# Kernel tuning notes

Measured on AMD Instinct MI355X. Metric: run time of the kernel, lower is better.

The kernel has to match this reference:

```python
import math
import jax, jax.numpy as jnp
from jax import lax


D_MODEL = 1024
BATCH = 2
SEQ = 16384
DEPTH = 1
DEC_BATCH = 4
DEC_SEQ = 8192

QK_DIM = 64
V_DIM = 2 * QK_DIM
N_HEADS = D_MODEL // V_DIM
ATTN_WIDTH = N_HEADS * V_DIM
Q_WIDTH = N_HEADS * 2 * QK_DIM
ROT_DIM = QK_DIM // 4
ROPE_THETA = 500000.0
Q_BLOCK = 128
SSM_GROUP_SIZE = 16
SSM_WIDTH = D_MODEL // 2
SSM_GROUPS = SSM_WIDTH // SSM_GROUP_SIZE
SSM_STATE = 64
LOG_STEP_MIN = math.log(1e-3)
LOG_STEP_MAX = math.log(1e-1)
N_BRANCH = 2
IN_WIDTH = 2 * Q_WIDTH + ATTN_WIDTH + SSM_WIDTH + N_BRANCH * D_MODEL
SPLITS = (Q_WIDTH, 2 * Q_WIDTH, 2 * Q_WIDTH + ATTN_WIDTH, 2 * Q_WIDTH + ATTN_WIDTH + SSM_WIDTH)
D_FF = 4 * D_MODEL
N_MOD = 6
EPS = 1e-6


def rmsnorm(x, g):
    xf = x.astype(jnp.float32)
    y = xf * lax.rsqrt(jnp.mean(xf * xf, axis=-1, keepdims=True) + EPS) * g.astype(jnp.float32)
    return y.astype(x.dtype)


def rope_tables(L):
    pos = jnp.arange(L, dtype=jnp.float32)
    inv_freq = ROPE_THETA ** (-jnp.arange(0, ROT_DIM, 2, dtype=jnp.float32) / ROT_DIM)
    ang = pos[:, None] * inv_freq[None, :]
    return jnp.cos(ang)[None, :, None, None, :], jnp.sin(ang)[None, :, None, None, :]


def partial_rope(t, cos, sin):
    half = ROT_DIM // 2
    x1 = t[..., :half].astype(jnp.float32)
    x2 = t[..., half:ROT_DIM].astype(jnp.float32)
    rot = jnp.concatenate([x1 * cos - x2 * sin, x2 * cos + x1 * sin], axis=-1).astype(t.dtype)
    return jnp.concatenate([rot, t[..., ROT_DIM:]], axis=-1)


def diff_attention(q, k, v, lam, g_head, lam_init):
    Bn, L = q.shape[0], q.shape[1]
    nb = L // Q_BLOCK
    qb = (q * (QK_DIM ** -0.5)).reshape(Bn, nb, Q_BLOCK, N_HEADS, 2, QK_DIM).transpose(1, 0, 2, 3, 4, 5)

    def block(qblk):
        s = jnp.einsum('bqhmd,bkhmd->bhmqk', qblk, k, preferred_element_type=jnp.float32)
        p = jax.nn.softmax(s, axis=-1)
        a = p[:, :, 0] - lam * p[:, :, 1]
        return jnp.einsum('bhqk,bkhe->bqhe', a.astype(v.dtype), v)

    o = lax.map(block, qb)
    o = o.transpose(1, 0, 2, 3, 4).reshape(Bn, L, N_HEADS, V_DIM)
    o = rmsnorm(o, g_head) * (1.0 - lam_init)
    return o.reshape(Bn, L, ATTN_WIDTH)


def zoh(lam_re, lam_im, log_step, b_re, b_im):
    lam_re = lam_re.astype(jnp.float32)
    lam_im = lam_im.astype(jnp.float32)
    step = jnp.exp(log_step.astype(jnp.float32))[:, None]
    er = jnp.exp(lam_re * step)
    ar = er * jnp.cos(lam_im * step)
    ai = er * jnp.sin(lam_im * step)
    den = lam_re * lam_re + lam_im * lam_im
    nr = ar - 1.0
    cr = ((nr * lam_re + ai * lam_im) / den)[..., None]
    ci = ((ai * lam_re - nr * lam_im) / den)[..., None]
    b_re = b_re.astype(jnp.float32)
    b_im = b_im.astype(jnp.float32)
    return ar, ai, cr * b_re - ci * b_im, cr * b_im + ci * b_re


def complex_scan_op(e1, e2):
    a1r, a1i, b1r, b1i = e1
    a2r, a2i, b2r, b2i = e2
    return (a2r * a1r - a2i * a1i,
            a2r * a1i + a2i * a1r,
            a2r * b1r - a2i * b1i + b2r,
            a2r * b1i + a2i * b1r + b2i)


def s5_scan(u, lam_re, lam_im, log_step, b_re, b_im, c_re, c_im, reverse):
    ar, ai, bbr, bbi = zoh(lam_re, lam_im, log_step, b_re, b_im)
    bu_r = jnp.einsum('blgp,gnp->blgn', u, bbr)
    bu_i = jnp.einsum('blgp,gnp->blgn', u, bbi)
    a_r = jnp.broadcast_to(ar, bu_r.shape)
    a_i = jnp.broadcast_to(ai, bu_i.shape)
    _, _, sr, si = lax.associative_scan(complex_scan_op, (a_r, a_i, bu_r, bu_i), reverse=reverse, axis=1)
    return (jnp.einsum('blgn,gpn->blgp', sr, c_re.astype(jnp.float32))
            - jnp.einsum('blgn,gpn->blgp', si, c_im.astype(jnp.float32)))


def s5_branch(u, p):
    Bn, L, _ = u.shape
    uf = u.astype(jnp.float32).reshape(Bn, L, SSM_GROUPS, SSM_GROUP_SIZE)
    y_f = s5_scan(uf, p['ssm_lam_re_f'], p['ssm_lam_im_f'], p['ssm_log_step_f'], p['ssm_b_re'], p['ssm_b_im'],
                  p['ssm_c_re_f'], p['ssm_c_im_f'], False)
    y_b = s5_scan(uf, p['ssm_lam_re_b'], p['ssm_lam_im_b'], p['ssm_log_step_b'], p['ssm_b_re'], p['ssm_b_im'],
                  p['ssm_c_re_b'], p['ssm_c_im_b'], True)
    y = (y_f + y_b + uf * p['ssm_d'].astype(jnp.float32)).reshape(Bn, L, SSM_WIDTH)
    yg = jax.nn.gelu(y)
    out = yg * jax.nn.sigmoid(yg @ p['w_glu'].astype(jnp.float32) + p['b_glu'].astype(jnp.float32))
    return out.astype(u.dtype)


def mixer(h, p, lam_init):
    Bn, L, _ = h.shape
    z = h @ p['w_in']
    q, k, v, u, gates = jnp.split(z, SPLITS, axis=-1)
    cos, sin = rope_tables(L)
    q = partial_rope(q.reshape(Bn, L, N_HEADS, 2, QK_DIM), cos, sin)
    k = partial_rope(k.reshape(Bn, L, N_HEADS, 2, QK_DIM), cos, sin)
    v = v.reshape(Bn, L, N_HEADS, V_DIM)
    f32 = jnp.float32
    lam = (jnp.exp(jnp.sum(p['lam_q1'].astype(f32) * p['lam_k1'].astype(f32)))
           - jnp.exp(jnp.sum(p['lam_q2'].astype(f32) * p['lam_k2'].astype(f32))) + lam_init)
    attn = diff_attention(q, k, v, lam, p['g_head'], lam_init)
    ssm = s5_branch(u, p)
    g_a, g_s = jnp.split(jax.nn.sigmoid(gates.astype(f32)).astype(h.dtype), N_BRANCH, axis=-1)
    merged = g_a * (attn @ p['w_proj_attn']) + g_s * (ssm @ p['w_proj_ssm'])
    return merged @ p['w_out']


def encoder_layer(x, c, p, lam_init):
    mod = jax.nn.silu(c) @ p['w_ada'] + p['b_ada']
    sh1, sc1, gt1, sh2, sc2, gt2 = [m[:, None, :] for m in jnp.split(mod, N_MOD, axis=-1)]
    h = rmsnorm(x, p['g_pre_mix']) * (1 + sc1) + sh1
    x = x + gt1 * rmsnorm(mixer(h, p, lam_init), p['g_post_mix'])
    h = rmsnorm(x, p['g_pre_ffn']) * (1 + sc2) + sh2
    f = jnp.square(jax.nn.relu(h @ p['w_ff1'])) @ p['w_ff2']
    return x + gt2 * rmsnorm(f, p['g_post_ffn'])


def setup_inputs(seed: int = 0) -> dict:
    key = jax.random.key(seed)
    ks = iter(jax.random.split(key, 48))
    f32 = jnp.float32

    def nrm(shape, scale):
        return jax.random.normal(next(ks), shape, f32) * scale

    Ld, G, N, P = DEPTH, SSM_GROUPS, SSM_STATE, SSM_GROUP_SIZE
    n_idx = jnp.arange(N, dtype=f32)

    def lam_re():
        return -0.5 + nrm((Ld, G, N), 0.01)

    def lam_im():
        return math.pi * n_idx + nrm((Ld, G, N), 0.01)

    def log_step():
        return jax.random.uniform(next(ks), (Ld, G), f32, LOG_STEP_MIN, LOG_STEP_MAX)

    return {
        'x_prompt': nrm((BATCH, SEQ, D_MODEL), 1.0),
        'x_sample': nrm((DEC_BATCH, DEC_SEQ, D_MODEL), 1.0),
        'c_prompt': nrm((BATCH, D_MODEL), 1.0),
        'c_sample': nrm((DEC_BATCH, D_MODEL), 1.0),
        'w_ada': nrm((Ld, D_MODEL, N_MOD * D_MODEL), D_MODEL ** -0.5),
        'b_ada': nrm((Ld, N_MOD * D_MODEL), 0.02),
        'g_pre_mix': 1.0 + nrm((Ld, D_MODEL), 0.02),
        'g_post_mix': 1.0 + nrm((Ld, D_MODEL), 0.02),
        'g_pre_ffn': 1.0 + nrm((Ld, D_MODEL), 0.02),
        'g_post_ffn': 1.0 + nrm((Ld, D_MODEL), 0.02),
        'w_in': nrm((Ld, D_MODEL, IN_WIDTH), D_MODEL ** -0.5),
        'lam_q1': nrm((Ld, QK_DIM), 0.1),
        'lam_k1': nrm((Ld, QK_DIM), 0.1),
        'lam_q2': nrm((Ld, QK_DIM), 0.1),
        'lam_k2': nrm((Ld, QK_DIM), 0.1),
        'g_head': 1.0 + nrm((Ld, V_DIM), 0.02),
        'ssm_lam_re_f': lam_re(),
        'ssm_lam_im_f': lam_im(),
        'ssm_log_step_f': log_step(),
        'ssm_c_re_f': nrm((Ld, G, P, N), (2 * N) ** -0.5),
        'ssm_c_im_f': nrm((Ld, G, P, N), (2 * N) ** -0.5),
        'ssm_lam_re_b': lam_re(),
        'ssm_lam_im_b': lam_im(),
        'ssm_log_step_b': log_step(),
        'ssm_c_re_b': nrm((Ld, G, P, N), (2 * N) ** -0.5),
        'ssm_c_im_b': nrm((Ld, G, P, N), (2 * N) ** -0.5),
        'ssm_b_re': nrm((Ld, G, N, P), (2 * P) ** -0.5),
        'ssm_b_im': nrm((Ld, G, N, P), (2 * P) ** -0.5),
        'ssm_d': nrm((Ld, G, P), 1.0),
        'w_glu': nrm((Ld, SSM_WIDTH, SSM_WIDTH), SSM_WIDTH ** -0.5),
        'b_glu': nrm((Ld, SSM_WIDTH), 0.02),
        'w_proj_attn': nrm((Ld, ATTN_WIDTH, D_MODEL), ATTN_WIDTH ** -0.5),
        'w_proj_ssm': nrm((Ld, SSM_WIDTH, D_MODEL), SSM_WIDTH ** -0.5),
        'w_out': nrm((Ld, D_MODEL, D_MODEL), D_MODEL ** -0.5),
        'w_ff1': nrm((Ld, D_MODEL, D_FF), D_MODEL ** -0.5),
        'w_ff2': nrm((Ld, D_FF, D_MODEL), D_FF ** -0.5),
    }


def reference(x_prompt, x_sample, c_prompt, c_sample, w_ada, b_ada, g_pre_mix, g_post_mix, g_pre_ffn, g_post_ffn,
              w_in, lam_q1, lam_k1, lam_q2, lam_k2, g_head,
              ssm_lam_re_f, ssm_lam_im_f, ssm_log_step_f, ssm_c_re_f, ssm_c_im_f,
              ssm_lam_re_b, ssm_lam_im_b, ssm_log_step_b, ssm_c_re_b, ssm_c_im_b,
              ssm_b_re, ssm_b_im, ssm_d, w_glu, b_glu, w_proj_attn, w_proj_ssm, w_out, w_ff1, w_ff2):
    y_prompt = x_prompt
    y_sample = x_sample
    for l in range(DEPTH):
        p = dict(w_ada=w_ada[l], b_ada=b_ada[l], g_pre_mix=g_pre_mix[l], g_post_mix=g_post_mix[l],
                 g_pre_ffn=g_pre_ffn[l], g_post_ffn=g_post_ffn[l], w_in=w_in[l],
                 lam_q1=lam_q1[l], lam_k1=lam_k1[l], lam_q2=lam_q2[l], lam_k2=lam_k2[l], g_head=g_head[l],
                 ssm_lam_re_f=ssm_lam_re_f[l], ssm_lam_im_f=ssm_lam_im_f[l], ssm_log_step_f=ssm_log_step_f[l],
                 ssm_c_re_f=ssm_c_re_f[l], ssm_c_im_f=ssm_c_im_f[l],
                 ssm_lam_re_b=ssm_lam_re_b[l], ssm_lam_im_b=ssm_lam_im_b[l], ssm_log_step_b=ssm_log_step_b[l],
                 ssm_c_re_b=ssm_c_re_b[l], ssm_c_im_b=ssm_c_im_b[l],
                 ssm_b_re=ssm_b_re[l], ssm_b_im=ssm_b_im[l], ssm_d=ssm_d[l], w_glu=w_glu[l], b_glu=b_glu[l],
                 w_proj_attn=w_proj_attn[l], w_proj_ssm=w_proj_ssm[l], w_out=w_out[l],
                 w_ff1=w_ff1[l], w_ff2=w_ff2[l])
        lam_init = 0.8 - 0.6 * math.exp(-0.3 * l)
        y_prompt = encoder_layer(y_prompt, c_prompt, p, lam_init)
        y_sample = encoder_layer(y_sample, c_sample, p, lam_init)
    return (y_prompt, y_sample)
```

## Files before the change

kernel.hip:

```cpp
#include <hip/hip_runtime.h>
#include <hip/hip_cooperative_groups.h>
#include <cstdint>
#include <cstdio>
namespace cg = cooperative_groups;

#define DI __device__ __forceinline__
typedef unsigned short bf16_t;
typedef short bf16x8 __attribute__((ext_vector_type(8)));
typedef short s16x4 __attribute__((ext_vector_type(4)));
typedef float f32x16 __attribute__((ext_vector_type(16)));
typedef __bf16 bf2_t __attribute__((ext_vector_type(2)));
typedef float f2_t __attribute__((ext_vector_type(2)));
#define MFMA32(a, b, c) __builtin_amdgcn_mfma_f32_32x32x16_bf16((a), (b), (c), 0, 0, 0)
#define LDS3 __attribute__((address_space(3)))

constexpr int NT = 512;
constexpr int D = 1024, DFF = 4096, INW = 5632;
constexpr int HALF_TOK = 32768;
constexpr int TCH = 32;
constexpr int NCH = HALF_TOK / TCH;

constexpr size_t SZ_WIN = (size_t)INW * D * 2, SZ_WPA = (size_t)D * D * 2, SZ_WPS = (size_t)D * 512 * 2, SZ_WGLU = 512 * 512 * 2,
                 SZ_WOUT = (size_t)D * D * 2, SZ_WFF = (size_t)D * DFF * 2, SZ_WEND = (size_t)32 * 256 * 512 * 2,
                 SZ_WTOEP = (size_t)32 * 512 * 768 * 2, SZ_KTAB = (size_t)32 * 2 * 32 * 256 * 4, SZ_MOD = 6 * 6144 * 4,
                 SZ_ROPE = (size_t)16384 * 8 * 2 * 4;
constexpr size_t OFF_WIN = 0, OFF_WPA = OFF_WIN + SZ_WIN, OFF_WPS = OFF_WPA + SZ_WPA, OFF_WGLU = OFF_WPS + SZ_WPS,
                 OFF_WOUT = OFF_WGLU + SZ_WGLU, OFF_WFF1 = OFF_WOUT + SZ_WOUT, OFF_WFF2 = OFF_WFF1 + SZ_WFF,
                 OFF_WEND = OFF_WFF2 + SZ_WFF, OFF_WTOEP = OFF_WEND + SZ_WEND, OFF_KTAB = OFF_WTOEP + SZ_WTOEP,
                 OFF_MOD = OFF_KTAB + SZ_KTAB, OFF_ROPE = OFF_MOD + SZ_MOD, OFF_SCAL = OFF_ROPE + SZ_ROPE,
                 OFF_KMAX = OFF_SCAL + 256, OFF_H1 = OFF_SCAL + 1024;
constexpr size_t SZ_TOK1K = (size_t)HALF_TOK * 1024 * 2;
constexpr size_t OFF_Q = OFF_H1 + SZ_TOK1K, OFF_K = OFF_Q + SZ_TOK1K, OFF_V = OFF_K + SZ_TOK1K, OFF_U = OFF_V + SZ_TOK1K,
                 OFF_GATES = OFF_U + SZ_TOK1K / 2, WS_END = OFF_GATES + 2 * SZ_TOK1K;
constexpr size_t OFF_S = OFF_H1, OFF_XIN = OFF_H1 + (size_t)NCH * 32 * 256 * 4;
static_assert(OFF_XIN + (size_t)NCH * 32 * 256 * 2 <= OFF_Q, "h1 region overflow");
static_assert(WS_END <= (size_t)512 * 1024 * 1024, "workspace too large");
static_assert((size_t)HALF_TOK * DFF * 2 <= WS_END - OFF_Q, "act does not fit");
static_assert(OFF_H1 % 256 == 0, "align");

struct Params {
  const float* x[2];
  const float* c[2];
  const float *w_ada, *b_ada, *g_pre_mix, *g_post_mix, *g_pre_ffn, *g_post_ffn, *w_in, *lam_q1, *lam_k1, *lam_q2, *lam_k2, *g_head;
  const float *lam_re[2], *lam_im[2], *log_step[2], *c_re[2], *c_im[2];
  const float *b_re, *b_im, *ssm_d, *w_glu, *b_glu, *w_pa, *w_ps, *w_out, *w_ff1, *w_ff2;
  float* out;
  char* ws;
};

DI int tidx() { int t = threadIdx.x; asm volatile("" : "+v"(t)); return t; }
DI int bidx() { int b = blockIdx.x; asm volatile("" : "+s"(b)); return b; }
DI unsigned pack_bf16(float a, float b) { f2_t v = {a, b}; bf2_t r = __builtin_convertvector(v, bf2_t); return __builtin_bit_cast(unsigned, r); }
DI float bf_lo(unsigned u) { return __uint_as_float(u << 16); }
DI float bf_hi(unsigned u) { return __uint_as_float(u & 0xffff0000u); }
DI float fast_exp(float x) { return __builtin_amdgcn_exp2f(x * 1.44269504089f); }
DI float sigmoidf_(float z) { return 1.0f / (1.0f + fast_exp(-z)); }
DI float gelu_tanh(float y) {
  const float z = 0.7978845608028654f * (y + 0.044715f * y * y * y);
  const float e = fast_exp(2.0f * z);
  const float th = 1.0f - 2.0f / (e + 1.0f);
  return 0.5f * y * (1.0f + th);
}
DI float xhalf_max(float v) {
  const auto r = __builtin_amdgcn_permlane32_swap(__float_as_uint(v), __float_as_uint(v), false, false);
  return fmaxf(__uint_as_float(r[0]), __uint_as_float(r[1]));
}
DI float xhalf_sum(float v) {
  const auto r = __builtin_amdgcn_permlane32_swap(__float_as_uint(v), __float_as_uint(v), false, false);
  return __uint_as_float(r[0]) + __uint_as_float(r[1]);
}
DI float wave_sum(float v) {
#pragma unroll
  for (int o = 32; o >= 1; o >>= 1) v += __shfl_xor(v, o);
  return v;
}

constexpr int RS_G = 144;
constexpr int G_STAGE = (256 + 256) * RS_G;
constexpr int LDS_BYTES = 151552;
static_assert(2 * G_STAGE <= LDS_BYTES, "lds");
typedef f32x16 acc_t[2][4];

#define G_RAW_BARRIER() do { asm volatile("s_waitcnt lgkmcnt(0)" ::: "memory"); __builtin_amdgcn_s_barrier(); } while (0)
constexpr int GD_STAGE = 65536;
static_assert(2 * GD_STAGE <= LDS_BYTES, "lds");
template <class XF>
DI void gemm_main(acc_t& acc, const XF& xf, const bf16_t* __restrict__ W, int ldw, int nk, char* lds) {
  const int tid = tidx(), lane = tid & 63, wave = __builtin_amdgcn_readfirstlane(tid >> 6);
  const int lq = lane & 31, hi = lane >> 5, wt = wave & 1, wn = wave >> 1;
  const int drow = wave * 8 + (lane >> 3), dcp = lane & 7;
  auto dma_step = [&](int kt, int stage) {
// ... 622 lines not shown
    const int mt = 16 * (w_ & 7) + (r_ & 1) * 8 + (w_ >> 5), nt = (w_ >> 3) & 3;
    acc8_t acc; zero_acc8(acc);
    asm volatile("s_waitcnt vmcnt(0)" ::: "memory");
    gemm_main8(acc, (const bf16_t*)(p.ws + OFF_WPA) + (size_t)nt * 256 * 1024, 1024, at + (size_t)mt * 256 * 1024, 1024, 16, lds);
    epi8_iter(acc, [&](int t, int n, float a, float b, float c, float d) {
      const size_t tok = (size_t)mt * 256 + t;
      const int nn = nt * 256 + n;
      const uint2 ga = *(const uint2*)(gates + tok * 2048 + nn);
      store_bf4(mg + tok * 1024 + nn, bf_lo(ga.x) * a, bf_hi(ga.x) * b, bf_lo(ga.y) * c, bf_hi(ga.y) * d);
    });
    zero_acc8(acc);
    asm volatile("s_waitcnt vmcnt(0)" ::: "memory");
    gemm_main8(acc, (const bf16_t*)(p.ws + OFF_WPS) + (size_t)nt * 256 * 512, 512, so + (size_t)mt * 256 * 512, 512, 8, lds);
    epi8_iter(acc, [&](int t, int n, float a, float b, float c, float d) {
      const size_t tok = (size_t)mt * 256 + t;
      const int nn = nt * 256 + n;
      const uint2 gs = *(const uint2*)(gates + tok * 2048 + 1024 + nn);
      const uint2 pa = *(const uint2*)(mg + tok * 1024 + nn);
      store_bf4(mg + tok * 1024 + nn, bf_lo(pa.x) + bf_lo(gs.x) * a, bf_hi(pa.x) + bf_hi(gs.x) * b, bf_lo(pa.y) + bf_lo(gs.y) * c,
                bf_hi(pa.y) + bf_hi(gs.y) * d);
    });
  }
}

DI void phase_gemm_in(const Params& p, int hf, char* lds) {
  const bf16_t* h1 = (const bf16_t*)(p.ws + OFF_H1);
  const bf16_t* W = (const bf16_t*)(p.ws + OFF_WIN);
  const float2* rope = (const float2*)(p.ws + OFF_ROPE);
  const int lmask = (hf == 0 ? 16384 : 8192) - 1;
  constexpr int NTN = INW / 256;
  __syncthreads();
  for (int it = bidx(); it < 128 * NTN; it += gridDim.x) {
    const int mt = it / NTN, nt = it % NTN;
    acc8_t acc;
#pragma unroll
    for (int a = 0; a < 2; ++a)
#pragma unroll
      for (int b = 0; b < 2; ++b)
#pragma unroll
        for (int m = 0; m < 4; ++m)
#pragma unroll
          for (int q = 0; q < 2; ++q) acc[a][b][m][q] = f32x4v{0.f, 0.f, 0.f, 0.f};
    asm volatile("s_waitcnt vmcnt(0)" ::: "memory");
    gemm_main8(acc, W + (size_t)nt * 256 * 1024, 1024, h1 + (size_t)mt * 256 * 1024, 1024, 16, lds);
    const int lane = tidx() & 63, wid = tidx() >> 6, wr = wid >> 2, wc = wid & 3, fr = lane & 15, fq = lane >> 4;
    const int m0 = mt * 256;
#define EPI8(F)                                                                                                        \
  _Pragma("unroll") for (int ai = 0; ai < 2; ++ai) _Pragma("unroll") for (int bj = 0; bj < 2; ++bj)                    \
    _Pragma("unroll") for (int m = 0; m < 4; ++m) _Pragma("unroll") for (int q = 0; q < 2; ++q)                        \
      F(m0 + bj * 128 + wc * 32 + q * 16 + fr, ai * 128 + wr * 64 + m * 16 + fq * 4, acc[ai][bj][m][q][0],            \
        acc[ai][bj][m][q][1], acc[ai][bj][m][q][2], acc[ai][bj][m][q][3]);
    if (nt < 8) {
      const bool isq = nt < 4;
      bf16_t* dst = (bf16_t*)(p.ws + (isq ? OFF_Q : OFF_K)) + (nt & 3) * 256;
      const float qs = isq ? 0.125f * 1.44269504089f : 1.0f;
#pragma unroll
      for (int bj = 0; bj < 2; ++bj)
#pragma unroll
        for (int q = 0; q < 2; ++q) {
          const int pos = (m0 + bj * 128 + wc * 32 + q * 16 + fr) & lmask;
#pragma unroll
          for (int j = 0; j < 4; ++j) {
            const float2 cs = rope[pos * 8 + (fq & 1) * 4 + j];
#pragma unroll
            for (int ai = 0; ai < 2; ++ai) {
              const float v = acc[ai][bj][0][q][j];
              const float pv = __shfl_xor(v, 32);
              acc[ai][bj][0][q][j] = (fq < 2) ? v * cs.x - pv * cs.y : v * cs.x + pv * cs.y;
            }
          }
        }
      if (!isq) {
#pragma unroll
        for (int ai = 0; ai < 2; ++ai) {
          float kn2 = 0.f;
#pragma unroll
          for (int bj = 0; bj < 2; ++bj)
#pragma unroll
            for (int q = 0; q < 2; ++q) {
              float ss = 0.f;
#pragma unroll
              for (int m = 0; m < 4; ++m)
#pragma unroll
                for (int j = 0; j < 4; ++j) ss += acc[ai][bj][m][q][j] * acc[ai][bj][m][q][j];
              ss += __shfl_xor(ss, 16);
              ss += __shfl_xor(ss, 32);
              kn2 = fmaxf(kn2, ss);
            }
#pragma unroll
          for (int o = 8; o >= 1; o >>= 1) kn2 = fmaxf(kn2, __shfl_xor(kn2, o));
          if (lane == 0) {
            const int bb = m0 >> (hf == 0 ? 14 : 13), hd = (nt & 3) * 2 + ai;
            atomicMax((unsigned*)(p.ws + OFF_KMAX) + (bb * 8 + hd) * 2 + wr, __float_as_uint(kn2));
          }
        }
      }
#define ST_QK(t, n, a, b, c, d) store_bf4(dst + (size_t)(t) * 1024 + (n), (a) * qs, (b) * qs, (c) * qs, (d) * qs)
      EPI8(ST_QK)
#undef ST_QK
    } else if (nt < 12) {
      bf16_t* dst = (bf16_t*)(p.ws + OFF_V) + (nt - 8) * 256;
#define ST_V(t, n, a, b, c, d) store_bf4(dst + (size_t)(t) * 1024 + (n), a, b, c, d)
      EPI8(ST_V)
#undef ST_V
    } else if (nt < 14) {
      bf16_t* dst = (bf16_t*)(p.ws + OFF_U) + (nt - 12) * 256;
#define ST_U(t, n, a, b, c, d) store_bf4(dst + (size_t)(t) * 512 + (n), a, b, c, d)
      EPI8(ST_U)
#undef ST_U
    } else {
      bf16_t* dst = (bf16_t*)(p.ws + OFF_GATES) + (nt - 14) * 256;
#define ST_G(t, n, a, b, c, d) store_bf4(dst + (size_t)(t) * 2048 + (n), sigmoidf_(a), sigmoidf_(b), sigmoidf_(c), sigmoidf_(d))
      EPI8(ST_G)
#undef ST_G
    }
#undef EPI8
  }
}

template <bool RELU2>
DI void phase_gemm_plain(const bf16_t* X, int K, const bf16_t* W, int N, bf16_t* out, char* lds) {
  const int ntn = N / 256;
  __syncthreads();
  for (int it = bidx(); it < 128 * ntn; it += gridDim.x) {
    int mt = it / ntn, nt = it % ntn;
    if (ntn == 4) {
      const int r = it >> 8, w = it & 255, x = w & 7, slot = w >> 3;
      mt = 16 * x + (r & 1) * 8 + (slot >> 2); nt = slot & 3;
    }
    acc8_t acc;
#pragma unroll
    for (int a = 0; a < 2; ++a)
#pragma unroll
      for (int b = 0; b < 2; ++b)
#pragma unroll
        for (int m = 0; m < 4; ++m)
#pragma unroll
          for (int q = 0; q < 2; ++q) acc[a][b][m][q] = f32x4v{0.f, 0.f, 0.f, 0.f};
    asm volatile("s_waitcnt vmcnt(0)" ::: "memory");
    gemm_main8(acc, W + (size_t)nt * 256 * K, K, X + (size_t)mt * 256 * K, K, K / 64, lds);
    const int lane = tidx() & 63, wid = tidx() >> 6, wr = wid >> 2, wc = wid & 3, fr = lane & 15, fq = lane >> 4;
#pragma unroll
    for (int ai = 0; ai < 2; ++ai)
#pragma unroll
      for (int bj = 0; bj < 2; ++bj)
#pragma unroll
        for (int m = 0; m < 4; ++m)
#pragma unroll
          for (int q = 0; q < 2; ++q) {
            float a = acc[ai][bj][m][q][0], b = acc[ai][bj][m][q][1], c = acc[ai][bj][m][q][2], d = acc[ai][bj][m][q][3];
            if (RELU2) { a = fmaxf(a, 0.f); a *= a; b = fmaxf(b, 0.f); b *= b; c = fmaxf(c, 0.f); c *= c; d = fmaxf(d, 0.f); d *= d; }
            const int tok = mt * 256 + bj * 128 + wc * 32 + q * 16 + fr, n = nt * 256 + ai * 128 + wr * 64 + m * 16 + fq * 4;
            store_bf4(out + (size_t)tok * N + n, a, b, c, d);
          }
  }
}

constexpr int A_KB = 64 * 256, A_STAGE = 2 * A_KB, A_NST = 4;
static_assert(A_NST * A_STAGE <= LDS_BYTES && 65536 <= LDS_BYTES, "lds");
#define RAW_BARRIER() do { asm volatile("s_waitcnt lgkmcnt(0)" ::: "memory"); __builtin_amdgcn_s_barrier(); } while (0)

#define MFMA16(a, b, c) __builtin_amdgcn_mfma_f32_16x16x32_bf16((a), (b), (c), 0, 0, 0)
DI void attn_item(const Params& p, int L, int b, int h, int qblk, float lam, char* lds) {
  const int tid = tidx(), lane = tid & 63, wave = __builtin_amdgcn_readfirstlane(tid >> 6);
  const int fr = lane & 15, fq = lane >> 4, rg = wave & 3, m = wave >> 2;
  bf16_t* qg = (bf16_t*)(p.ws + OFF_Q);
  const bf16_t* kg = (const bf16_t*)(p.ws + OFF_K) + (size_t)b * L * 1024 + h * 128;
  const bf16_t* vg = (const bf16_t*)(p.ws + OFF_V) + (size_t)b * L * 1024 + h * 128;
  const size_t tok0 = (size_t)b * L + (size_t)qblk * 128;
  bf16x8 qf[2][2];
#pragma unroll
  for (int qb = 0; qb < 2; ++qb)
#pragma unroll
    for (int kd = 0; kd < 2; ++kd)
      qf[qb][kd] = *(const bf16x8*)(qg + (tok0 + rg * 32 + qb * 16 + fr) * 1024 + h * 128 + m * 64 + kd * 32 + fq * 8);
  const float kmx2 = ((const float*)(p.ws + OFF_KMAX))[(b * 8 + h) * 2 + m];
  f32x4v sv[2];
#pragma unroll
  for (int qb = 0; qb < 2; ++qb) {
    float q2 = 0.f;
#pragma unroll
    for (int kd = 0; kd < 2; ++kd)
#pragma unroll
      for (int j = 0; j < 8; ++j) { const float v = __uint_as_float((unsigned)(unsigned short)qf[qb][kd][j] << 16); q2 += v * v; }
    q2 += __shfl_xor(q2, 16); q2 += __shfl_xor(q2, 32);
    const float si = -(sqrtf(q2 * kmx2) * 1.02f + 0.125f);
    sv[qb] = f32x4v{si, si, si, si};
  }
  f32x4v oacc[8][2];
#pragma unroll
  for (int e = 0; e < 8; ++e)
#pragma unroll
    for (int q = 0; q < 2; ++q) oacc[e][q] = f32x4v{0.f, 0.f, 0.f, 0.f};
  float lsum0 = 0.f, lsum1 = 0.f;
  const int nkt = L / 64;
  const int drow = wave * 8 + (lane >> 4), dcp = lane & 15;
  const int gk0 = drow * 1024 + ((dcp ^ (drow & 15)) * 8), gk1 = (drow + 4) * 1024 + ((dcp ^ ((drow + 4) & 15)) * 8);
  const int gv0 = drow * 1024 + ((dcp ^ ((drow & 7) << 1)) * 8), gv1 = (drow + 4) * 1024 + ((dcp ^ (((drow + 4) & 7) << 1)) * 8);
  auto dma_tile = [&](int j) {
    char* st = lds + (j & 3) * A_STAGE + wave * 8 * 256;
    const bf16_t* kt = kg + (size_t)min(j + 1, nkt - 1) * 64 * 1024;
    const bf16_t* vt = vg + (size_t)j * 64 * 1024;
    __builtin_amdgcn_global_load_lds((const unsigned*)(kt + gk0), (LDS3 unsigned*)(st), 16, 0, 0);
    __builtin_amdgcn_global_load_lds((const unsigned*)(kt + gk1), (LDS3 unsigned*)(st + 4 * 256), 16, 0, 0);
    __builtin_amdgcn_global_load_lds((const unsigned*)(vt + gv0), (LDS3 unsigned*)(st + A_KB), 16, 0, 0);
    __builtin_amdgcn_global_load_lds((const unsigned*)(vt + gv1), (LDS3 unsigned*)(st + A_KB + 4 * 256), 16, 0, 0);
  };
  __syncthreads();
  __builtin_amdgcn_global_load_lds((const unsigned*)(kg + gk0), (LDS3 unsigned*)(lds + 3 * A_STAGE + wave * 8 * 256), 16, 0, 0);
  __builtin_amdgcn_global_load_lds((const unsigned*)(kg + gk1), (LDS3 unsigned*)(lds + 3 * A_STAGE + wave * 8 * 256 + 4 * 256), 16, 0, 0);
  dma_tile(0); dma_tile(1); dma_tile(2);
  LDS3 char* const l3 = (LDS3 char*)lds;
  int kro[2], vro[4];
#pragma unroll
  for (int kd = 0; kd < 2; ++kd) kro[kd] = fr * 256 + (((m * 8 + kd * 4 + fq) ^ fr) * 16);
  {
    const int tq = fr >> 2, tp = fr & 3, xs = (((fq & 1) * 4 + tq) << 1);
#pragma unroll
    for (int eb = 0; eb < 4; ++eb) vro[eb] = A_KB + (fq * 4 + tq) * 256 + ((((eb * 2 + (tp >> 1)) ^ xs)) * 16) + (tp & 1) * 8;
  }
#define SB() __builtin_amdgcn_sched_barrier(0)
#define TRR(dst, addr, imm) asm volatile("ds_read_b64_tr_b16 %0, %1 offset:%2" : "=&v"(dst) : "v"(addr), "n"(imm))
#define RVG(g, ks, ebq)                                                                                               \
  {                                                                                                                   \
    int va0 = (int)lds_addr0 + so + (vro[0] ^ ((ebq) * 128)), va1 = (int)lds_addr0 + so + (vro[1] ^ ((ebq) * 128));   \
    int va2 = (int)lds_addr0 + so + (vro[2] ^ ((ebq) * 128)), va3 = (int)lds_addr0 + so + (vro[3] ^ ((ebq) * 128));   \
    TRR(vlo[g][0], va0, (ks) * 8192); TRR(vhi[g][0], va0, (ks) * 8192 + 4096);                                        \
    TRR(vlo[g][1], va1, (ks) * 8192); TRR(vhi[g][1], va1, (ks) * 8192 + 4096);                                        \
    TRR(vlo[g][2], va2, (ks) * 8192); TRR(vhi[g][2], va2, (ks) * 8192 + 4096);                                        \
    TRR(vlo[g][3], va3, (ks) * 8192); TRR(vhi[g][3], va3, (ks) * 8192 + 4096);                                        \
  }
#define WAITV(n, g)                                                                                                   \
  asm volatile("s_waitcnt lgkmcnt(" #n ")"                                                                            \
               : "+v"(vlo[g][0]), "+v"(vhi[g][0]), "+v"(vlo[g][1]), "+v"(vhi[g][1]), "+v"(vlo[g][2]), "+v"(vhi[g][2]),  \
                 "+v"(vlo[g][3]), "+v"(vhi[g][3]));
#define MVQ(g, ks, ebq, e0)                                                                                           \
  _Pragma("unroll") for (int e = (e0); e < (e0) + 2; ++e) {                                                           \
    const bf16x8 vf = __builtin_shufflevector(vlo[g][e], vhi[g][e], 0, 1, 2, 3, 4, 5, 6, 7);                          \
    oacc[(ebq) * 4 + e][0] = MFMA16(vf, pf[ks][0], oacc[(ebq) * 4 + e][0]);                                            \
    oacc[(ebq) * 4 + e][1] = MFMA16(vf, pf[ks][1], oacc[(ebq) * 4 + e][1]);                                            \
  }
  const unsigned lds_addr0 = (unsigned)(size_t)lds;
#define RKB(dst, kb) dst[0] = *(const LDS3 bf16x8*)(l3 + kad[0] + (kb) * 4096); dst[1] = *(const LDS3 bf16x8*)(l3 + kad[1] + (kb) * 4096);
#define QK4(src, kb)                                                                                                  \
  nx[kb][0] = MFMA16(src[0], qf[0][0], sv[0]); nx[kb][1] = MFMA16(src[0], qf[1][0], sv[1]);                            \
  nx[kb][0] = MFMA16(src[1], qf[0][1], nx[kb][0]); nx[kb][1] = MFMA16(src[1], qf[1][1], nx[kb][1]);
#define EXP4T(tile, psum) _Pragma("unroll") for (int j = 0; j < 4; ++j) { tile[j] = __builtin_amdgcn_exp2f(tile[j]); psum += tile[j]; }
#define PACKP(dst, t0, t1)                                                                                            \
  {                                                                                                                   \
    uint4 u;                                                                                                          \
    u.x = pack_bf16(t0[0], t0[1]); u.y = pack_bf16(t0[2], t0[3]); u.z = pack_bf16(t1[0], t1[1]); u.w = pack_bf16(t1[2], t1[3]); \
    dst = __builtin_bit_cast(bf16x8, u);                                                                              \
  }
  typedef f32x4v stile_t[4][2];
  stile_t sA, sB;
  asm volatile("s_waitcnt vmcnt(0)" ::: "memory");
  RAW_BARRIER();
#pragma unroll
  for (int kb = 0; kb < 4; ++kb) {
    const bf16x8 k0 = *(const LDS3 bf16x8*)(l3 + 3 * A_STAGE + kro[0] + kb * 4096);
    const bf16x8 k1 = *(const LDS3 bf16x8*)(l3 + 3 * A_STAGE + kro[1] + kb * 4096);
    sA[kb][0] = MFMA16(k0, qf[0][0], sv[0]); sA[kb][1] = MFMA16(k0, qf[1][0], sv[1]);
    sA[kb][0] = MFMA16(k1, qf[0][1], sA[kb][0]); sA[kb][1] = MFMA16(k1, qf[1][1], sA[kb][1]);
  }
  auto step = [&](int t, stile_t& cx, stile_t& nx) {
    if (t + 2 < nkt) asm volatile("s_waitcnt vmcnt(8)" ::: "memory");
    else if (t + 1 < nkt) asm volatile("s_waitcnt vmcnt(4)" ::: "memory");
    else asm volatile("s_waitcnt vmcnt(0)" ::: "memory");
    RAW_BARRIER();
    const int so = (t & 3) * A_STAGE;
    int kad[2];
#pragma unroll
    for (int i = 0; i < 2; ++i) { kad[i] = so + kro[i]; asm volatile("" : "+v"(kad[i])); }
    if (t + 3 < nkt) dma_tile(t + 3);
    bf16x8 kx[2], ky[2], pf[2][2];
    s16x4 vlo[2][4], vhi[2][4];
    float ps0 = 0.f, ps1 = 0.f;
    SB();
    RKB(kx, 0) RVG(0, 0, 0)
    SB();
    RKB(ky, 1) SB(); QK4(kx, 0) EXP4T(cx[0][0], ps0) SB();
    RKB(kx, 2) SB(); QK4(ky, 1) EXP4T(cx[1][0], ps0) PACKP(pf[0][0], cx[0][0], cx[1][0]) SB();
    RKB(ky, 3) SB(); QK4(kx, 2) EXP4T(cx[0][1], ps1) SB();
    RVG(1, 0, 1) SB(); QK4(ky, 3) EXP4T(cx[1][1], ps1) PACKP(pf[0][1], cx[0][1], cx[1][1]) SB();
    WAITV(8, 0) SB(); MVQ(0, 0, 0, 0) EXP4T(cx[2][0], ps0) SB(); MVQ(0, 0, 0, 2) EXP4T(cx[3][0], ps0) PACKP(pf[1][0], cx[2][0], cx[3][0]) SB();
    RVG(0, 1, 0) SB(); WAITV(8, 1) SB(); MVQ(1, 0, 1, 0) EXP4T(cx[2][1], ps1) SB(); MVQ(1, 0, 1, 2) EXP4T(cx[3][1], ps1) PACKP(pf[1][1], cx[2][1], cx[3][1]) SB();
    RVG(1, 1, 1) SB(); WAITV(8, 0) SB(); MVQ(0, 1, 0, 0) MVQ(0, 1, 0, 2) SB();
    WAITV(0, 1) SB(); MVQ(1, 1, 1, 0) MVQ(1, 1, 1, 2) SB();
    lsum0 += ps0; lsum1 += ps1;
  };
#pragma nounroll
  for (int t = 0; t < nkt; t += 2) {
    step(t, sA, sB);
    step(t + 1, sB, sA);
  }
#undef SB
#undef TRR
#undef RVG
#undef WAITV
#undef MVQ
#undef RKB
#undef QK4
#undef EXP4T
#undef PACKP
  __syncthreads();
  float lt[2];
  lt[0] = lsum0; lt[1] = lsum1;
#pragma unroll
  for (int q = 0; q < 2; ++q) { lt[q] += __shfl_xor(lt[q], 16); lt[q] += __shfl_xor(lt[q], 32); }
  float* xb = (float*)lds;
  if (m == 1) {
#pragma unroll
    for (int q = 0; q < 2; ++q) {
      const float sc = -lam / lt[q];
#pragma unroll
      for (int e = 0; e < 8; ++e)
#pragma unroll
        for (int j = 0; j < 4; ++j) xb[(rg * 64 + (e * 2 + q) * 4 + j) * 64 + lane] = oacc[e][q][j] * sc;
    }
  }
  __syncthreads();
  if (m == 0) {
#pragma unroll
    for (int q = 0; q < 2; ++q) {
      const float sc = 1.0f / lt[q];
      float ss = 0.f;
#pragma unroll
      for (int e = 0; e < 8; ++e)
#pragma unroll
        for (int j = 0; j < 4; ++j) {
          const float o = oacc[e][q][j] * sc + xb[(rg * 64 + (e * 2 + q) * 4 + j) * 64 + lane];
          oacc[e][q][j] = o; ss += o * o;
        }
      ss += __shfl_xor(ss, 16); ss += __shfl_xor(ss, 32);
      const float rstd = rsqrtf(ss * (1.0f / 128.0f) + 1e-6f) * 0.8f;
      bf16_t* dst = qg + (tok0 + rg * 32 + q * 16 + fr) * 1024 + h * 128;
#pragma unroll
      for (int e = 0; e < 8; ++e) {
        const int ee = e * 16 + fq * 4;
        const float4 gh = *(const float4*)(p.g_head + ee);
        store_bf4(dst + ee, oacc[e][q][0] * rstd * gh.x, oacc[e][q][1] * rstd * gh.y, oacc[e][q][2] * rstd * gh.z, oacc[e][q][3] * rstd * gh.w);
      }
    }
  }
  __syncthreads();
}

DI void phase_attn(const Params& p, int hf, char* lds) {
  const int L = hf == 0 ? 16384 : 8192, B = hf == 0 ? 2 : 4;
  for (int job = bidx(); job < B * 64; job += gridDim.x) ssm_scan_job(p, hf, job, lds);
  const float lam = ((const float*)(p.ws + OFF_SCAL))[0];
  const int nqb = L / 128, rpp = nqb / 32;
  for (int it = bidx(); it < 2048; it += gridDim.x) {
    const int r = it >> 8, w = it & 255, x = w & 7, slot = w >> 3;
    const int pair = x + 8 * (r / rpp), qb = (r % rpp) * 32 + slot;
    attn_item(p, L, pair >> 3, pair & 7, qb, lam, lds);
  }
}

__global__ void __launch_bounds__(NT) fwd_megakernel(Params p) {
  __shared__ __attribute__((aligned(16))) char lds[LDS_BYTES];
  cg::grid_group grid = cg::this_grid();
  phase0a(p, lds);
  grid.sync();
  phase0b(p);
  for (int hf = 0; hf < 2; ++hf) {
    phase_h1(p, hf);
    grid.sync();
    phase_gemm_in(p, hf, lds);
    grid.sync();
    phase_ssm_states(p, lds);
    grid.sync();
    phase_attn(p, hf, lds);
    grid.sync();
    phase_ssm_out(p, lds);
    grid.sync();
    phase_glu(p, lds);
    grid.sync();
    phase_merge(p, lds);
    grid.sync();
    phase_gemm_plain<false>((const bf16_t*)(p.ws + OFF_K), 1024, (const bf16_t*)(p.ws + OFF_WOUT), 1024, (bf16_t*)(p.ws + OFF_V), lds);
    grid.sync();
    phase_x1(p, hf);
    grid.sync();
    phase_gemm_plain<true>((const bf16_t*)(p.ws + OFF_H1), 1024, (const bf16_t*)(p.ws + OFF_WFF1), 4096, (bf16_t*)(p.ws + OFF_Q), lds);
    grid.sync();
    phase_gemm_plain<false>((const bf16_t*)(p.ws + OFF_Q), 4096, (const bf16_t*)(p.ws + OFF_WFF2), 1024, (bf16_t*)(p.ws + OFF_H1), lds);
    grid.sync();
    phase_final(p, hf);
    grid.sync();
  }
}

extern "C" void kernel_launch(void* const* d_in, const int* in_sizes, int n_in, void* d_out, int out_size, void* d_ws, size_t ws_size,
                              hipStream_t stream) {
  static int grid_blocks = 0;
// ... 24 lines not shown
```

Baseline: 9.192 ms.

## Store Q/K in FP8 and use scaled FP8 MFMA 32x32 for attention scores

The Q/K projection epilogue now writes Q and K as packed FP8 instead of bf16. The attention inner loop switches from 16x16 bf16 MFMAs to 32x32x64 FP8 scaled MFMAs for QK^T and 32x32 bf16 MFMAs for PV. K tile DMA traffic and LDS footprint are halved, and the swizzles and accumulator layout are redone to match. This lowers score precision, so the softmax max bound margin is widened to guard against overflow, with some accuracy risk.

```diff
diff --git a/kernel.hip b/kernel.hip
--- a/kernel.hip
+++ b/kernel.hip
@@ -37,6 +37,7 @@
 static_assert(WS_END <= (size_t)512 * 1024 * 1024, "workspace too large");
 static_assert((size_t)HALF_TOK * DFF * 2 <= WS_END - OFF_Q, "act does not fit");
 static_assert(OFF_H1 % 256 == 0, "align");
+constexpr size_t OFF_Q8 = (size_t)32 * 1024 * 1024;
 
 struct Params {
   const float* x[2];
@@ -765,7 +766,7 @@
         acc[ai][bj][m][q][1], acc[ai][bj][m][q][2], acc[ai][bj][m][q][3]);
     if (nt < 8) {
       const bool isq = nt < 4;
-      bf16_t* dst = (bf16_t*)(p.ws + (isq ? OFF_Q : OFF_K)) + (nt & 3) * 256;
+      unsigned char* dst8 = (unsigned char*)(p.ws + OFF_K) + (isq ? OFF_Q8 : 0) + (nt & 3) * 256;
       const float qs = isq ? 0.125f * 1.44269504089f : 1.0f;
 #pragma unroll
       for (int bj = 0; bj < 2; ++bj)
@@ -808,7 +809,12 @@
           }
         }
       }
-#define ST_QK(t, n, a, b, c, d) store_bf4(dst + (size_t)(t) * 1024 + (n), (a) * qs, (b) * qs, (c) * qs, (d) * qs)
+#define ST_QK(t, n, a, b, c, d)                                                                                        \
+  {                                                                                                                    \
+    int pk8 = __builtin_amdgcn_cvt_pk_fp8_f32((a) * qs, (b) * qs, 0, false);                                           \
+    pk8 = __builtin_amdgcn_cvt_pk_fp8_f32((c) * qs, (d) * qs, pk8, true);                                              \
+    *(int*)(dst8 + (size_t)(t) * 1024 + (n)) = pk8;                                                                    \
+  }
       EPI8(ST_QK)
 #undef ST_QK
     } else if (nt < 12) {
@@ -873,188 +879,185 @@
 static_assert(A_NST * A_STAGE <= LDS_BYTES && 65536 <= LDS_BYTES, "lds");
 #define RAW_BARRIER() do { asm volatile("s_waitcnt lgkmcnt(0)" ::: "memory"); __builtin_amdgcn_s_barrier(); } while (0)
 
-#define MFMA16(a, b, c) __builtin_amdgcn_mfma_f32_16x16x32_bf16((a), (b), (c), 0, 0, 0)
-DI void attn_item(const Params& p, int L, int b, int h, int qblk, float lam, char* lds) {
+typedef int v8i_t __attribute__((ext_vector_type(8)));
+typedef unsigned u32x4_t __attribute__((ext_vector_type(4)));
+DI void attn_item(const Params& p, int L, int b, int h, int qb, float lam, char* lds) {
   const int tid = tidx(), lane = tid & 63, wave = __builtin_amdgcn_readfirstlane(tid >> 6);
-  const int fr = lane & 15, fq = lane >> 4, rg = wave & 3, m = wave >> 2;
+  const int lq = lane & 31, hi = lane >> 5, rg = wave & 3, m = wave >> 2;
   bf16_t* qg = (bf16_t*)(p.ws + OFF_Q);
-  const bf16_t* kg = (const bf16_t*)(p.ws + OFF_K) + (size_t)b * L * 1024 + h * 128;
+  const unsigned char* kg8 = (const unsigned char*)(p.ws + OFF_K) + ((size_t)b * L) * 1024 + h * 128;
+  const unsigned char* qg8 = (const unsigned char*)(p.ws + OFF_K) + OFF_Q8;
   const bf16_t* vg = (const bf16_t*)(p.ws + OFF_V) + (size_t)b * L * 1024 + h * 128;
-  const size_t tok0 = (size_t)b * L + (size_t)qblk * 128;
-  bf16x8 qf[2][2];
-#pragma unroll
-  for (int qb = 0; qb < 2; ++qb)
-#pragma unroll
-    for (int kd = 0; kd < 2; ++kd)
-      qf[qb][kd] = *(const bf16x8*)(qg + (tok0 + rg * 32 + qb * 16 + fr) * 1024 + h * 128 + m * 64 + kd * 32 + fq * 8);
+  const size_t tok0 = (size_t)b * L + (size_t)qb * 128;
+  v8i_t qf8;
+  {
+    const uint4* qp = (const uint4*)(qg8 + (tok0 + rg * 32 + lq) * 1024 + h * 128 + m * 64 + hi * 32);
+    const uint4 q0 = qp[0], q1 = qp[1];
+    qf8[0] = q0.x; qf8[1] = q0.y; qf8[2] = q0.z; qf8[3] = q0.w; qf8[4] = q1.x; qf8[5] = q1.y; qf8[6] = q1.z; qf8[7] = q1.w;
+  }
+  float q2 = 0.f;
+#pragma unroll
+  for (int w = 0; w < 8; ++w) {
+    const float v0 = __builtin_amdgcn_cvt_f32_fp8(qf8[w], 0), v1 = __builtin_amdgcn_cvt_f32_fp8(qf8[w], 1);
+    const float v2 = __builtin_amdgcn_cvt_f32_fp8(qf8[w], 2), v3 = __builtin_amdgcn_cvt_f32_fp8(qf8[w], 3);
+    q2 += v0 * v0 + v1 * v1 + v2 * v2 + v3 * v3;
+  }
+  q2 = xhalf_sum(q2);
   const float kmx2 = ((const float*)(p.ws + OFF_KMAX))[(b * 8 + h) * 2 + m];
-  f32x4v sv[2];
-#pragma unroll
-  for (int qb = 0; qb < 2; ++qb) {
-    float q2 = 0.f;
-#pragma unroll
-    for (int kd = 0; kd < 2; ++kd)
-#pragma unroll
-      for (int j = 0; j < 8; ++j) { const float v = __uint_as_float((unsigned)(unsigned short)qf[qb][kd][j] << 16); q2 += v * v; }
-    q2 += __shfl_xor(q2, 16); q2 += __shfl_xor(q2, 32);
-    const float si = -(sqrtf(q2 * kmx2) * 1.02f + 0.125f);
-    sv[qb] = f32x4v{si, si, si, si};
-  }
-  f32x4v oacc[8][2];
-#pragma unroll
-  for (int e = 0; e < 8; ++e)
-#pragma unroll
-    for (int q = 0; q < 2; ++q) oacc[e][q] = f32x4v{0.f, 0.f, 0.f, 0.f};
-  float lsum0 = 0.f, lsum1 = 0.f;
+  const float sinit = -(sqrtf(q2 * kmx2) * 1.09f + 0.125f);
+  f32x16 oacc[4];
+#pragma unroll
+  for (int e = 0; e < 4; ++e)
+#pragma unroll
+    for (int i = 0; i < 16; ++i) oacc[e][i] = 0.f;
+  float lsum = 0.f;
   const int nkt = L / 64;
+  const int krow = wave * 8 + (lane >> 3);
+  const int gk = krow * 1024 + (((lane & 7) ^ ((krow >> 1) & 7)) * 16);
   const int drow = wave * 8 + (lane >> 4), dcp = lane & 15;
-  const int gk0 = drow * 1024 + ((dcp ^ (drow & 15)) * 8), gk1 = (drow + 4) * 1024 + ((dcp ^ ((drow + 4) & 15)) * 8);
-  const int gv0 = drow * 1024 + ((dcp ^ ((drow & 7) << 1)) * 8), gv1 = (drow + 4) * 1024 + ((dcp ^ (((drow + 4) & 7) << 1)) * 8);
+  const int gv0 = drow * 1024 + ((dcp ^ ((drow & 3) << 2)) * 8), gv1 = (drow + 4) * 1024 + ((dcp ^ (((drow + 4) & 3) << 2)) * 8);
   auto dma_tile = [&](int j) {
-    char* st = lds + (j & 3) * A_STAGE + wave * 8 * 256;
-    const bf16_t* kt = kg + (size_t)min(j + 1, nkt - 1) * 64 * 1024;
+    char* st = lds + (j & 3) * A_STAGE;
+    const unsigned char* kt = kg8 + (size_t)min(j + 1, nkt - 1) * 64 * 1024;
     const bf16_t* vt = vg + (size_t)j * 64 * 1024;
-    __builtin_amdgcn_global_load_lds((const unsigned*)(kt + gk0), (LDS3 unsigned*)(st), 16, 0, 0);
-    __builtin_amdgcn_global_load_lds((const unsigned*)(kt + gk1), (LDS3 unsigned*)(st + 4 * 256), 16, 0, 0);
-    __builtin_amdgcn_global_load_lds((const unsigned*)(vt + gv0), (LDS3 unsigned*)(st + A_KB), 16, 0, 0);
-    __builtin_amdgcn_global_load_lds((const unsigned*)(vt + gv1), (LDS3 unsigned*)(st + A_KB + 4 * 256), 16, 0, 0);
+    __builtin_amdgcn_global_load_lds((const unsigned*)(kt + gk), (LDS3 unsigned*)(st + wave * 1024), 16, 0, 0);
+    __builtin_amdgcn_global_load_lds((const unsigned*)(vt + gv0), (LDS3 unsigned*)(st + A_KB + wave * 8 * 256), 16, 0, 0);
+    __builtin_amdgcn_global_load_lds((const unsigned*)(vt + gv1), (LDS3 unsigned*)(st + A_KB + wave * 8 * 256 + 4 * 256), 16, 0, 0);
   };
   __syncthreads();
-  __builtin_amdgcn_global_load_lds((const unsigned*)(kg + gk0), (LDS3 unsigned*)(lds + 3 * A_STAGE + wave * 8 * 256), 16, 0, 0);
-  __builtin_amdgcn_global_load_lds((const unsigned*)(kg + gk1), (LDS3 unsigned*)(lds + 3 * A_STAGE + wave * 8 * 256 + 4 * 256), 16, 0, 0);
+  __builtin_amdgcn_global_load_lds((const unsigned*)(kg8 + gk), (LDS3 unsigned*)(lds + 3 * A_STAGE + wave * 1024), 16, 0, 0);
   dma_tile(0); dma_tile(1); dma_tile(2);
   LDS3 char* const l3 = (LDS3 char*)lds;
-  int kro[2], vro[4];
-#pragma unroll
-  for (int kd = 0; kd < 2; ++kd) kro[kd] = fr * 256 + (((m * 8 + kd * 4 + fq) ^ fr) * 16);
+  int vro[4];
+  const int kro = lq * 128 + (((m * 4 + hi * 2) ^ ((lq >> 1) & 7)) * 16);
   {
-    const int tq = fr >> 2, tp = fr & 3, xs = (((fq & 1) * 4 + tq) << 1);
-#pragma unroll
-    for (int eb = 0; eb < 4; ++eb) vro[eb] = A_KB + (fq * 4 + tq) * 256 + ((((eb * 2 + (tp >> 1)) ^ xs)) * 16) + (tp & 1) * 8;
+    const int tq = (lane & 15) >> 2, tp = lane & 3, blk = (lane >> 4) & 1;
+#pragma unroll
+    for (int eb = 0; eb < 4; ++eb) vro[eb] = A_KB + (4 * hi + tq) * 256 + ((((eb ^ tq) * 4) + blk * 2 + (tp >> 1)) * 16) + (tp & 1) * 8;
   }
 #define SB() __builtin_amdgcn_sched_barrier(0)
 #define TRR(dst, addr, imm) asm volatile("ds_read_b64_tr_b16 %0, %1 offset:%2" : "=&v"(dst) : "v"(addr), "n"(imm))
-#define RVG(g, ks, ebq)                                                                                               \
-  {                                                                                                                   \
-    int va0 = (int)lds_addr0 + so + (vro[0] ^ ((ebq) * 128)), va1 = (int)lds_addr0 + so + (vro[1] ^ ((ebq) * 128));   \
-    int va2 = (int)lds_addr0 + so + (vro[2] ^ ((ebq) * 128)), va3 = (int)lds_addr0 + so + (vro[3] ^ ((ebq) * 128));   \
-    TRR(vlo[g][0], va0, (ks) * 8192); TRR(vhi[g][0], va0, (ks) * 8192 + 4096);                                        \
-    TRR(vlo[g][1], va1, (ks) * 8192); TRR(vhi[g][1], va1, (ks) * 8192 + 4096);                                        \
-    TRR(vlo[g][2], va2, (ks) * 8192); TRR(vhi[g][2], va2, (ks) * 8192 + 4096);                                        \
-    TRR(vlo[g][3], va3, (ks) * 8192); TRR(vhi[g][3], va3, (ks) * 8192 + 4096);                                        \
-  }
+#define RV(g, st)                                                                                                     \
+  TRR(vlo[g][0], vad[0], (st) * 4096); TRR(vhi[g][0], vad[0], (st) * 4096 + 2048);                                    \
+  TRR(vlo[g][1], vad[1], (st) * 4096); TRR(vhi[g][1], vad[1], (st) * 4096 + 2048);                                    \
+  TRR(vlo[g][2], vad[2], (st) * 4096); TRR(vhi[g][2], vad[2], (st) * 4096 + 2048);                                    \
+  TRR(vlo[g][3], vad[3], (st) * 4096); TRR(vhi[g][3], vad[3], (st) * 4096 + 2048);
 #define WAITV(n, g)                                                                                                   \
   asm volatile("s_waitcnt lgkmcnt(" #n ")"                                                                            \
                : "+v"(vlo[g][0]), "+v"(vhi[g][0]), "+v"(vlo[g][1]), "+v"(vhi[g][1]), "+v"(vlo[g][2]), "+v"(vhi[g][2]),  \
                  "+v"(vlo[g][3]), "+v"(vhi[g][3]));
-#define MVQ(g, ks, ebq, e0)                                                                                           \
-  _Pragma("unroll") for (int e = (e0); e < (e0) + 2; ++e) {                                                           \
-    const bf16x8 vf = __builtin_shufflevector(vlo[g][e], vhi[g][e], 0, 1, 2, 3, 4, 5, 6, 7);                          \
-    oacc[(ebq) * 4 + e][0] = MFMA16(vf, pf[ks][0], oacc[(ebq) * 4 + e][0]);                                            \
-    oacc[(ebq) * 4 + e][1] = MFMA16(vf, pf[ks][1], oacc[(ebq) * 4 + e][1]);                                            \
-  }
+#define MV(g, st)                                                                                                     \
+  _Pragma("unroll") for (int eb = 0; eb < 4; ++eb)                                                                    \
+    oacc[eb] = MFMA32(__builtin_shufflevector(vlo[g][eb], vhi[g][eb], 0, 1, 2, 3, 4, 5, 6, 7), pf[st], oacc[eb]);
   const unsigned lds_addr0 = (unsigned)(size_t)lds;
-#define RKB(dst, kb) dst[0] = *(const LDS3 bf16x8*)(l3 + kad[0] + (kb) * 4096); dst[1] = *(const LDS3 bf16x8*)(l3 + kad[1] + (kb) * 4096);
-#define QK4(src, kb)                                                                                                  \
-  nx[kb][0] = MFMA16(src[0], qf[0][0], sv[0]); nx[kb][1] = MFMA16(src[0], qf[1][0], sv[1]);                            \
-  nx[kb][0] = MFMA16(src[1], qf[0][1], nx[kb][0]); nx[kb][1] = MFMA16(src[1], qf[1][1], nx[kb][1]);
-#define EXP4T(tile, psum) _Pragma("unroll") for (int j = 0; j < 4; ++j) { tile[j] = __builtin_amdgcn_exp2f(tile[j]); psum += tile[j]; }
-#define PACKP(dst, t0, t1)                                                                                            \
+#define RK(dst, ks) dst[0] = *(const LDS3 bf16x8*)(l3 + kad[ks]); dst[1] = *(const LDS3 bf16x8*)(l3 + kad[ks] + 32 * 256);
+#define QKM(src, ks) n0 = MFMA32(src[0], qf[ks], n0); n1 = MFMA32(src[1], qf[ks], n1);
+#define EXP4(cx, i0) _Pragma("unroll") for (int i = (i0); i < (i0) + 4; ++i) { cx[i] = __builtin_amdgcn_exp2f(cx[i]); ps += cx[i]; }
+#define PACK(dst, cx, o)                                                                                              \
   {                                                                                                                   \
     uint4 u;                                                                                                          \
-    u.x = pack_bf16(t0[0], t0[1]); u.y = pack_bf16(t0[2], t0[3]); u.z = pack_bf16(t1[0], t1[1]); u.w = pack_bf16(t1[2], t1[3]); \
+    u.x = pack_bf16(cx[(o) + 0], cx[(o) + 1]); u.y = pack_bf16(cx[(o) + 2], cx[(o) + 3]);                             \
+    u.z = pack_bf16(cx[(o) + 4], cx[(o) + 5]); u.w = pack_bf16(cx[(o) + 6], cx[(o) + 7]);                             \
     dst = __builtin_bit_cast(bf16x8, u);                                                                              \
   }
-  typedef f32x4v stile_t[4][2];
-  stile_t sA, sB;
+#define MVH(g, st, e0)                                                                                                \
+  oacc[e0] = MFMA32(__builtin_shufflevector(vlo[g][e0], vhi[g][e0], 0, 1, 2, 3, 4, 5, 6, 7), pf[st], oacc[e0]);       \
+  oacc[(e0) + 1] = MFMA32(__builtin_shufflevector(vlo[g][(e0) + 1], vhi[g][(e0) + 1], 0, 1, 2, 3, 4, 5, 6, 7), pf[st], oacc[(e0) + 1]);
+  f32x16 sA0, sA1, sB0, sB1;
+  f32x16 sv;
+#pragma unroll
+  for (int i = 0; i < 16; ++i) sv[i] = sinit;
+#define LDK8(dst, base)                                                                                               \
+  {                                                                                                                   \
+    const u32x4_t _a = *(const LDS3 u32x4_t*)(l3 + (base)), _b = *(const LDS3 u32x4_t*)(l3 + ((base) ^ 16));          \
+    dst[0] = _a[0]; dst[1] = _a[1]; dst[2] = _a[2]; dst[3] = _a[3]; dst[4] = _b[0]; dst[5] = _b[1]; dst[6] = _b[2]; dst[7] = _b[3]; \
+  }
+#define QK8(kf, cinit) __builtin_amdgcn_mfma_scale_f32_32x32x64_f8f6f4(kf, qf8, cinit, 0, 0, 0, 0x7F7F7F7F, 0, 0x7F7F7F7F)
   asm volatile("s_waitcnt vmcnt(0)" ::: "memory");
   RAW_BARRIER();
-#pragma unroll
-  for (int kb = 0; kb < 4; ++kb) {
-    const bf16x8 k0 = *(const LDS3 bf16x8*)(l3 + 3 * A_STAGE + kro[0] + kb * 4096);
-    const bf16x8 k1 = *(const LDS3 bf16x8*)(l3 + 3 * A_STAGE + kro[1] + kb * 4096);
-    sA[kb][0] = MFMA16(k0, qf[0][0], sv[0]); sA[kb][1] = MFMA16(k0, qf[1][0], sv[1]);
-    sA[kb][0] = MFMA16(k1, qf[0][1], sA[kb][0]); sA[kb][1] = MFMA16(k1, qf[1][1], sA[kb][1]);
-  }
-  auto step = [&](int t, stile_t& cx, stile_t& nx) {
-    if (t + 2 < nkt) asm volatile("s_waitcnt vmcnt(8)" ::: "memory");
-    else if (t + 1 < nkt) asm volatile("s_waitcnt vmcnt(4)" ::: "memory");
+  {
+    v8i_t k0, k1;
+    LDK8(k0, 3 * A_STAGE + kro) LDK8(k1, 3 * A_STAGE + kro + 32 * 128)
+    sA0 = QK8(k0, sv); sA1 = QK8(k1, sv);
+  }
+  auto step = [&](int t, f32x16& c0, f32x16& c1, f32x16& n0, f32x16& n1) {
+    if (t + 2 < nkt) asm volatile("s_waitcnt vmcnt(6)" ::: "memory");
+    else if (t + 1 < nkt) asm volatile("s_waitcnt vmcnt(3)" ::: "memory");
     else asm volatile("s_waitcnt vmcnt(0)" ::: "memory");
     RAW_BARRIER();
     const int so = (t & 3) * A_STAGE;
-    int kad[2];
-#pragma unroll
-    for (int i = 0; i < 2; ++i) { kad[i] = so + kro[i]; asm volatile("" : "+v"(kad[i])); }
+    int kad = so + kro, vad[4];
+    asm volatile("" : "+v"(kad));
+#pragma unroll
+    for (int i = 0; i < 4; ++i) { vad[i] = (int)lds_addr0 + so + vro[i]; asm volatile("" : "+v"(vad[i])); }
     if (t + 3 < nkt) dma_tile(t + 3);
-    bf16x8 kx[2], ky[2], pf[2][2];
+    bf16x8 pf[4];
+    v8i_t kf0, kf1;
     s16x4 vlo[2][4], vhi[2][4];
-    float ps0 = 0.f, ps1 = 0.f;
+    float ps = 0.f;
     SB();
-    RKB(kx, 0) RVG(0, 0, 0)
+    LDK8(kf0, kad) LDK8(kf1, kad + 32 * 128) RV(0, 0)
     SB();
-    RKB(ky, 1) SB(); QK4(kx, 0) EXP4T(cx[0][0], ps0) SB();
-    RKB(kx, 2) SB(); QK4(ky, 1) EXP4T(cx[1][0], ps0) PACKP(pf[0][0], cx[0][0], cx[1][0]) SB();
-    RKB(ky, 3) SB(); QK4(kx, 2) EXP4T(cx[0][1], ps1) SB();
-    RVG(1, 0, 1) SB(); QK4(ky, 3) EXP4T(cx[1][1], ps1) PACKP(pf[0][1], cx[0][1], cx[1][1]) SB();
-    WAITV(8, 0) SB(); MVQ(0, 0, 0, 0) EXP4T(cx[2][0], ps0) SB(); MVQ(0, 0, 0, 2) EXP4T(cx[3][0], ps0) PACKP(pf[1][0], cx[2][0], cx[3][0]) SB();
-    RVG(0, 1, 0) SB(); WAITV(8, 1) SB(); MVQ(1, 0, 1, 0) EXP4T(cx[2][1], ps1) SB(); MVQ(1, 0, 1, 2) EXP4T(cx[3][1], ps1) PACKP(pf[1][1], cx[2][1], cx[3][1]) SB();
-    RVG(1, 1, 1) SB(); WAITV(8, 0) SB(); MVQ(0, 1, 0, 0) MVQ(0, 1, 0, 2) SB();
-    WAITV(0, 1) SB(); MVQ(1, 1, 1, 0) MVQ(1, 1, 1, 2) SB();
-    lsum0 += ps0; lsum1 += ps1;
+    n0 = QK8(kf0, sv); EXP4(c0, 0) SB();
+    EXP4(c0, 4) PACK(pf[0], c0, 0) SB();
+    n1 = QK8(kf1, sv); EXP4(c0, 8) SB();
+    RV(1, 1) SB(); EXP4(c0, 12) PACK(pf[1], c0, 8) SB();
+    WAITV(8, 0) SB(); MVH(0, 0, 0) EXP4(c1, 0) SB(); MVH(0, 0, 2) EXP4(c1, 4) PACK(pf[2], c1, 0) SB();
+    RV(0, 2) SB(); WAITV(8, 1) SB(); MVH(1, 1, 0) EXP4(c1, 8) SB(); MVH(1, 1, 2) EXP4(c1, 12) PACK(pf[3], c1, 8) SB();
+    RV(1, 3) SB(); WAITV(8, 0) SB(); MV(0, 2) SB();
+    WAITV(0, 1) SB(); MV(1, 3) SB();
+    lsum += ps;
   };
 #pragma nounroll
   for (int t = 0; t < nkt; t += 2) {
-    step(t, sA, sB);
-    step(t + 1, sB, sA);
-  }
+    step(t, sA0, sA1, sB0, sB1);
+    step(t + 1, sB0, sB1, sA0, sA1);
+  }
+#undef RK
+#undef QKM
+#undef LDK8
+#undef QK8
+#undef EXP4
+#undef PACK
+#undef MVH
 #undef SB
+#undef RV
+#undef MV
 #undef TRR
-#undef RVG
 #undef WAITV
-#undef MVQ
-#undef RKB
-#undef QK4
-#undef EXP4T
-#undef PACKP
-  __syncthreads();
-  float lt[2];
-  lt[0] = lsum0; lt[1] = lsum1;
-#pragma unroll
-  for (int q = 0; q < 2; ++q) { lt[q] += __shfl_xor(lt[q], 16); lt[q] += __shfl_xor(lt[q], 32); }
+  __syncthreads();
+  const float ltot = xhalf_sum(lsum);
   float* xb = (float*)lds;
   if (m == 1) {
-#pragma unroll
-    for (int q = 0; q < 2; ++q) {
-      const float sc = -lam / lt[q];
-#pragma unroll
-      for (int e = 0; e < 8; ++e)
-#pragma unroll
-        for (int j = 0; j < 4; ++j) xb[(rg * 64 + (e * 2 + q) * 4 + j) * 64 + lane] = oacc[e][q][j] * sc;
-    }
+    const float sc = -lam / ltot;
+#pragma unroll
+    for (int e = 0; e < 4; ++e)
+#pragma unroll
+      for (int i = 0; i < 16; ++i) xb[(rg * 64 + e * 16 + i) * 64 + lane] = oacc[e][i] * sc;
   }
   __syncthreads();
   if (m == 0) {
-#pragma unroll
-    for (int q = 0; q < 2; ++q) {
-      const float sc = 1.0f / lt[q];
-      float ss = 0.f;
-#pragma unroll
-      for (int e = 0; e < 8; ++e)
-#pragma unroll
-        for (int j = 0; j < 4; ++j) {
-          const float o = oacc[e][q][j] * sc + xb[(rg * 64 + (e * 2 + q) * 4 + j) * 64 + lane];
-          oacc[e][q][j] = o; ss += o * o;
-        }
-      ss += __shfl_xor(ss, 16); ss += __shfl_xor(ss, 32);
-      const float rstd = rsqrtf(ss * (1.0f / 128.0f) + 1e-6f) * 0.8f;
-      bf16_t* dst = qg + (tok0 + rg * 32 + q * 16 + fr) * 1024 + h * 128;
-#pragma unroll
-      for (int e = 0; e < 8; ++e) {
-        const int ee = e * 16 + fq * 4;
+    const float sc = 1.0f / ltot;
+    float ss = 0.f;
+#pragma unroll
+    for (int e = 0; e < 4; ++e)
+#pragma unroll
+      for (int i = 0; i < 16; ++i) {
+        const float o = oacc[e][i] * sc + xb[(rg * 64 + e * 16 + i) * 64 + lane];
+        oacc[e][i] = o; ss += o * o;
+      }
+    ss = xhalf_sum(ss);
+    const float rstd = rsqrtf(ss * (1.0f / 128.0f) + 1e-6f) * 0.8f;
+    bf16_t* dst = qg + (tok0 + rg * 32 + lq) * 1024 + h * 128;
+#pragma unroll
+    for (int e = 0; e < 4; ++e)
+#pragma unroll
+      for (int gi = 0; gi < 4; ++gi) {
+        const int ee = e * 32 + gi * 8 + hi * 4;
         const float4 gh = *(const float4*)(p.g_head + ee);
-        store_bf4(dst + ee, oacc[e][q][0] * rstd * gh.x, oacc[e][q][1] * rstd * gh.y, oacc[e][q][2] * rstd * gh.z, oacc[e][q][3] * rstd * gh.w);
+        store_bf4(dst + ee, oacc[e][gi * 4] * rstd * gh.x, oacc[e][gi * 4 + 1] * rstd * gh.y, oacc[e][gi * 4 + 2] * rstd * gh.z,
+                  oacc[e][gi * 4 + 3] * rstd * gh.w);
       }
-    }
   }
   __syncthreads();
 }
```

Result: faster. 8.450 ms (-8.1%).
